# Kernel optimization log

Hardware: AMD Instinct MI355X
Metric: run time of the kernel (lower is better)

## Reference

```python
import jax, jax.numpy as jnp
from jax import lax

D_MODEL = 1024
BATCH = 2
SEQ = 8192
DEPTH = 2
DEC_BATCH = 128
DEC_SEQ = 8
PAST_LEN = 8192

RWKV_HEAD = 64
RWKV_HEADS = D_MODEL // RWKV_HEAD
DECAY_LORA = 64
ICL_LORA = 64
GN_EPS = 64e-5
ATT_HEAD_DIM = 64
ATT_HEADS = D_MODEL // ATT_HEAD_DIM
ATT_KV_HEADS = 4
ATT_GROUP = ATT_HEADS // ATT_KV_HEADS
WINDOW = 128
BLOCK = WINDOW
ATT_SCALE = ATT_HEAD_DIM ** -0.5
NEG = -1e30
N_A = (DEPTH + 1) // 2
N_B = DEPTH // 2
ALPHA = (2 * DEPTH) ** 0.25
BETA = (8 * DEPTH) ** -0.25
LN_EPS = 1e-5


def layer_norm(x, g, b):
    xf = x.astype(jnp.float32)
    mu = jnp.mean(xf, -1, keepdims=True)
    var = jnp.mean(jnp.square(xf - mu), -1, keepdims=True)
    return ((xf - mu) * lax.rsqrt(var + LN_EPS) * g.astype(jnp.float32) + b.astype(jnp.float32)).astype(x.dtype)


def rwkv7_mixer(x, shift_prev, wkv0, mu, w_in, w0, w1, w2, a0, a1, a2, k_k, k_a, r_k, gn_g, gn_b, w_out):
    B, T, D = x.shape
    H, N = RWKV_HEADS, RWKV_HEAD
    f32 = jnp.float32
    x_prev = jnp.concatenate([shift_prev[:, None, :].astype(x.dtype), x[:, :-1]], axis=1)
    xx = x_prev - x
    xs = x[None] + xx[None] * mu[:, None, None, :]
    rkvg = jnp.einsum('pbtd,pde->pbte', xs[:4], w_in)
    r, k, v, g = rkvg[0], rkvg[1], rkvg[2], rkvg[3]
    wl = (w0 + jnp.tanh(xs[4] @ w1) @ w2).astype(f32)
    decay = jnp.exp(-jnp.exp(-jax.nn.softplus(-wl) - 0.5))
    a = jax.nn.sigmoid((a0 + (xs[5] @ a1) @ a2).astype(f32))
    heads = lambda t: t.reshape(B, T, H, N)
    kk = heads(k.astype(f32) * k_k.astype(f32))
    kk = kk / jnp.maximum(jnp.sqrt(jnp.sum(kk * kk, -1, keepdims=True)), 1e-12)
    kf = k.astype(f32) * (1.0 + (a - 1.0) * k_a.astype(f32))
    rh, kh, vh, ah, wh = heads(r.astype(f32)), heads(kf), heads(v.astype(f32)), heads(a), heads(decay)
    seq = (jnp.moveaxis(rh, 1, 0), jnp.moveaxis(wh, 1, 0), jnp.moveaxis(kh, 1, 0),
           jnp.moveaxis(vh, 1, 0), jnp.moveaxis(kk, 1, 0), jnp.moveaxis(kk * ah, 1, 0))

    def step(S, inp):
        r_t, w_t, k_t, v_t, kk_t, b_t = inp
        sa = jnp.einsum('bhvk,bhk->bhv', S, kk_t)
        S = S * w_t[:, :, None, :] - sa[..., None] * b_t[:, :, None, :] + v_t[..., None] * k_t[:, :, None, :]
        return S, jnp.einsum('bhvk,bhk->bhv', S, r_t)

    S_fin, ys = lax.scan(step, wkv0.astype(f32), seq)
    y = jnp.moveaxis(ys, 0, 1)
    m = jnp.mean(y, -1, keepdims=True)
    var = jnp.mean(jnp.square(y - m), -1, keepdims=True)
    y = (y - m) * lax.rsqrt(var + GN_EPS) * gn_g.astype(f32).reshape(H, N) + gn_b.astype(f32).reshape(H, N)
    y = y + jnp.sum(rh * kh * r_k.astype(f32), -1, keepdims=True) * vh
    out = (y.reshape(B, T, D).astype(x.dtype) * jax.nn.silu(g)) @ w_out
    return out, x[:, -1], S_fin.astype(x.dtype)


def swa_project(x, w_in):
    B, T, _ = x.shape
    HQ, HKV = ATT_HEADS * ATT_HEAD_DIM, ATT_KV_HEADS * ATT_HEAD_DIM
    z = x @ w_in
    q = z[..., :HQ].reshape(B, T, ATT_KV_HEADS, ATT_GROUP, ATT_HEAD_DIM)
    k = z[..., HQ:HQ + HKV].reshape(B, T, ATT_KV_HEADS, ATT_HEAD_DIM)
    v = z[..., HQ + HKV:HQ + 2 * HKV].reshape(B, T, ATT_KV_HEADS, ATT_HEAD_DIM)
    gate = z[..., HQ + 2 * HKV:]
    return q, k, v, gate


def alibi_slopes():
    h = jnp.arange(1, ATT_HEADS + 1, dtype=jnp.float32)
    return jnp.exp2(-8.0 * h / ATT_HEADS).reshape(ATT_KV_HEADS, ATT_GROUP)


def window_attend(q, k, v, q_pos, k_pos, sinks):
    s = jnp.einsum('bnqhgd,bnshd->bnhgqs', q, k, preferred_element_type=jnp.float32) * ATT_SCALE
    dist = q_pos[:, :, None] - k_pos[:, None, :]
    live = (dist >= 0) & (dist < WINDOW) & (k_pos[:, None, :] >= 0)
    s = s - alibi_slopes()[None, None, :, :, None, None] * dist.astype(jnp.float32)[None, :, None, None]
    s = jnp.where(live[None, :, None, None], s, NEG)
    sink = jnp.broadcast_to(sinks.astype(jnp.float32).reshape(ATT_KV_HEADS, ATT_GROUP)[None, None, :, :, None, None],
                            s.shape[:-1] + (1,))
    p = jax.nn.softmax(jnp.concatenate([s, sink], -1), axis=-1)[..., :-1]
    return jnp.einsum('bnhgqs,bnshd->bnqhgd', p.astype(v.dtype), v)


def swa_prompt(x, w_in, sinks, w_out):
    B, T, _ = x.shape
    nb = T // BLOCK
    q, k, v, gate = swa_project(x, w_in)
    qb = q.reshape(B, nb, BLOCK, ATT_KV_HEADS, ATT_GROUP, ATT_HEAD_DIM)
    kb = k.reshape(B, nb, BLOCK, ATT_KV_HEADS, ATT_HEAD_DIM)
    vb = v.reshape(B, nb, BLOCK, ATT_KV_HEADS, ATT_HEAD_DIM)
    band = lambda t: jnp.concatenate([jnp.concatenate([jnp.zeros_like(t[:, :1]), t[:, :-1]], 1), t], 2)
    pos = jnp.arange(T, dtype=jnp.int32).reshape(nb, BLOCK)
    k_pos = jnp.concatenate([pos - BLOCK, pos], 1)
    o = window_attend(qb, band(kb), band(vb), pos, k_pos, sinks).reshape(B, T, -1)
    out = (o * jax.nn.silu(gate)) @ w_out
    keep = min(WINDOW, T)
    return out, k[:, T - keep:], v[:, T - keep:]


def swa_sample(x, buf_k, buf_v, w_in, sinks, w_out):
    B, T, _ = x.shape
    wb = buf_k.shape[1]
    q, k, v, gate = swa_project(x, w_in)
    keys = jnp.concatenate([buf_k.astype(k.dtype), k], 1)
    vals = jnp.concatenate([buf_v.astype(v.dtype), v], 1)
    q_pos = PAST_LEN + jnp.arange(T, dtype=jnp.int32)
    k_pos = jnp.concatenate([PAST_LEN - wb + jnp.arange(wb, dtype=jnp.int32), q_pos])
    o = window_attend(q[:, None], keys[:, None], vals[:, None], q_pos[None], k_pos[None], sinks)[:, 0]
    out = (o.reshape(B, T, -1) * jax.nn.silu(gate)) @ w_out
    return out, keys[:, T:], vals[:, T:]


def setup_inputs(seed: int = 0) -> dict:
    key = jax.random.key(seed)
    ks = jax.random.split(key, 26)
    f32 = jnp.float32
    D, H, N = D_MODEL, RWKV_HEADS, RWKV_HEAD
    HQ, HKV = ATT_HEADS * ATT_HEAD_DIM, ATT_KV_HEADS * ATT_HEAD_DIM
    wb = min(WINDOW, PAST_LEN)
    nrm = lambda k, shape, s: s * jax.random.normal(k, shape, f32)
    att_cols = jnp.concatenate([jnp.ones((HQ + HKV,), f32), jnp.full((HKV,), BETA, f32), jnp.ones((HQ,), f32)])
    return {
        'x_prompt': nrm(ks[0], (BATCH, SEQ, D), 1.0),
        'x_sample': nrm(ks[1], (DEC_BATCH, DEC_SEQ, D), 1.0),
        'state_wkv': nrm(ks[2], (N_A, DEC_BATCH, H, N, N), 0.3),
        'state_shift': nrm(ks[3], (N_A, DEC_BATCH, D), 1.0),
        'cache_win_k': nrm(ks[4], (N_B, DEC_BATCH, wb, ATT_KV_HEADS, ATT_HEAD_DIM), 1.0),
        'cache_win_v': nrm(ks[5], (N_B, DEC_BATCH, wb, ATT_KV_HEADS, ATT_HEAD_DIM), 1.0),
        'ln_g': 1.0 + nrm(ks[6], (DEPTH, D), 0.05),
        'ln_b': nrm(ks[7], (DEPTH, D), 0.02),
        'rwkv_mu': jax.random.uniform(ks[8], (N_A, 6, D), f32),
        'rwkv_w_in': nrm(ks[9], (N_A, 4, D, D), D ** -0.5) * jnp.array([1.0, 1.0, BETA, 1.0], f32)[None, :, None, None],
        'rwkv_w0': jax.random.uniform(ks[10], (N_A, D), f32, -6.0, 1.0),
        'rwkv_w1': nrm(ks[11], (N_A, D, DECAY_LORA), D ** -0.5),
        'rwkv_w2': nrm(ks[12], (N_A, DECAY_LORA, D), 0.5 * DECAY_LORA ** -0.5),
        'rwkv_a0': nrm(ks[13], (N_A, D), 0.3),
        'rwkv_a1': nrm(ks[14], (N_A, D, ICL_LORA), D ** -0.5),
        'rwkv_a2': nrm(ks[15], (N_A, ICL_LORA, D), 0.5 * ICL_LORA ** -0.5),
        'rwkv_k_k': 0.85 + nrm(ks[16], (N_A, D), 0.05),
        'rwkv_k_a': 1.0 + nrm(ks[17], (N_A, D), 0.05),
        'rwkv_r_k': nrm(ks[18], (N_A, H, N), 0.1),
        'rwkv_gn_g': 1.0 + nrm(ks[19], (N_A, D), 0.05),
        'rwkv_gn_b': nrm(ks[20], (N_A, D), 0.02),
        'rwkv_w_out': nrm(ks[21], (N_A, D, D), BETA * D ** -0.5),
        'att_w_in': nrm(ks[22], (N_B, D, 2 * HQ + 2 * HKV), D ** -0.5) * att_cols,
        'att_sinks': nrm(ks[23], (N_B, ATT_HEADS), 1.0),
        'att_w_out': nrm(ks[24], (N_B, HQ, D), BETA * HQ ** -0.5),
    }


def reference(x_prompt, x_sample, state_wkv, state_shift, cache_win_k, cache_win_v, ln_g, ln_b,
              rwkv_mu, rwkv_w_in, rwkv_w0, rwkv_w1, rwkv_w2, rwkv_a0, rwkv_a1, rwkv_a2, rwkv_k_k,
              rwkv_k_a, rwkv_r_k, rwkv_gn_g, rwkv_gn_b, rwkv_w_out, att_w_in, att_sinks, att_w_out):
    xp, xs = x_prompt, x_sample
    bp = xp.shape[0]
    wkv_p, sh_p, wk_p, wv_p = [], [], [], []
    wkv_s, sh_s, wk_s, wv_s = [], [], [], []
    for i in range(DEPTH):
        j = i // 2
        if i % 2 == 0:
            prm = (rwkv_mu[j], rwkv_w_in[j], rwkv_w0[j], rwkv_w1[j], rwkv_w2[j], rwkv_a0[j], rwkv_a1[j],
                   rwkv_a2[j], rwkv_k_k[j], rwkv_k_a[j], rwkv_r_k[j], rwkv_gn_g[j], rwkv_gn_b[j], rwkv_w_out[j])
            zero_shift = jnp.zeros((bp, D_MODEL), xp.dtype)
            zero_wkv = jnp.zeros((bp, RWKV_HEADS, RWKV_HEAD, RWKV_HEAD), xp.dtype)
            dp, shp, Sp = rwkv7_mixer(xp, zero_shift, zero_wkv, *prm)
            ds, shs, Ss = rwkv7_mixer(xs, state_shift[j], state_wkv[j], *prm)
            wkv_p.append(Sp); sh_p.append(shp); wkv_s.append(Ss); sh_s.append(shs)
        else:
            dp, kp, vp = swa_prompt(xp, att_w_in[j], att_sinks[j], att_w_out[j])
            ds, ksn, vsn = swa_sample(xs, cache_win_k[j], cache_win_v[j], att_w_in[j], att_sinks[j], att_w_out[j])
            wk_p.append(kp); wv_p.append(vp); wk_s.append(ksn); wv_s.append(vsn)
        xp = layer_norm(ALPHA * xp + dp, ln_g[i], ln_b[i])
        xs = layer_norm(ALPHA * xs + ds, ln_g[i], ln_b[i])
    new_wkv_prompt = jnp.stack(wkv_p)
    new_shift_prompt = jnp.stack(sh_p)
    new_win_k_prompt = jnp.stack(wk_p)
    new_win_v_prompt = jnp.stack(wv_p)
    new_wkv_sample = jnp.stack(wkv_s)
    new_shift_sample = jnp.stack(sh_s)
    new_win_k_sample = jnp.stack(wk_s)
    new_win_v_sample = jnp.stack(wv_s)
    return (xp, xs, new_wkv_prompt, new_shift_prompt, new_win_k_prompt, new_win_v_prompt,
            new_wkv_sample, new_shift_sample, new_win_k_sample, new_win_v_sample)
```

## Files before the change

kernel.hip:

```cpp
#include <hip/hip_runtime.h>
#include <hip/hip_cooperative_groups.h>
#include <stdint.h>
#include <cstdio>
namespace cg = cooperative_groups;

#ifndef PHMASK
#define PHMASK 0xFFF
#endif
#ifndef PROBE
#define PROBE 0
#endif
#ifndef REPMASK
#define REPMASK 0
#endif
#ifndef MULTI_LAUNCH
#define MULTI_LAUNCH 0
#endif

typedef unsigned short bf16_t;
typedef _Float16 f16_t;
typedef __attribute__((ext_vector_type(8))) short bf16x8;
typedef __attribute__((ext_vector_type(4))) float f32x4;
typedef __attribute__((ext_vector_type(4))) unsigned u32x4;

// ... 52 lines not shown
__device__ __forceinline__ float quad_sum(float x) {
  x += __builtin_bit_cast(float, __builtin_amdgcn_update_dpp(0, __builtin_bit_cast(int, x), 0xB1, 0xF, 0xF, true));
  x += __builtin_bit_cast(float, __builtin_amdgcn_update_dpp(0, __builtin_bit_cast(int, x), 0x4E, 0xF, 0xF, true));
  return x;
}
__device__ __forceinline__ float sigmoidf_(float x) { return 1.f / (1.f + __expf(-x)); }
__device__ __forceinline__ const float* xin_row(const Params& P, int m) {
  return (m < NPR) ? (P.x_prompt + (size_t)m * DM) : (P.x_sample + (size_t)(m - NPR) * DM);
}

#define XB_TMO      128
#define XB_XCNT(j)  (256  + 64 * (j))
#define XB_XSUB(j)  (1280 + 64 * (j))
#define XB_XGEN(j)  (2304 + 64 * (j))
#define XB_TOP      3328
#define XB_TOPGEN   3392
#define XCD_BAR_WORDS 3456
#define XB_SPIN_CAP (1u << 22)
#define LAS __attribute__((address_space(3)))
__device__ __forceinline__ unsigned xb_ld(unsigned* p) { return __hip_atomic_load(p, __ATOMIC_RELAXED, __HIP_MEMORY_SCOPE_AGENT); }
__device__ __forceinline__ unsigned xb_add(unsigned* p, unsigned v) { return __hip_atomic_fetch_add(p, v, __ATOMIC_RELAXED, __HIP_MEMORY_SCOPE_AGENT); }
__device__ __forceinline__ unsigned xb_xcc_id() { return (unsigned)__builtin_amdgcn_s_getreg((3 << 11) | 20) & 0xFu; }
#define XB_SPIN(cond, bar) do { unsigned _sp = 0; while (cond) { __builtin_amdgcn_s_sleep(1); \
    if ((++_sp & 255u) == 0u) { if (xb_ld(&(bar)[XB_TMO])) break; if (_sp > XB_SPIN_CAP) { atomicAdd(&(bar)[XB_TMO], 1u); break; } } } } while (0)
struct XcdBarrier { unsigned* bar; unsigned x; volatile LAS unsigned* st; };
__device__ __forceinline__ XcdBarrier xcd_barrier_post(unsigned* bar, volatile LAS unsigned* st) {
  XcdBarrier b; b.bar = bar; b.x = xb_xcc_id(); b.st = st;
  if (threadIdx.x == 0) (void)xb_add(&bar[XB_XCNT(b.x)], 1u);
  return b;
}
__device__ __forceinline__ void xcd_barrier_complete(unsigned* bar, unsigned x, unsigned& nloc, unsigned& nx) {
  const unsigned G = gridDim.x * gridDim.y * gridDim.z;
  unsigned sum, cnt, mine, sp = 0u;
  for (;;) {
    sum = 0u; cnt = 0u; mine = 0u;
#pragma unroll
    for (unsigned j = 0; j < 16; ++j) { const unsigned c = xb_ld(&bar[XB_XCNT(j)]); sum += c; cnt += (c > 0u) ? 1u : 0u; mine = (j == x) ? c : mine; }
    if (sum == G) break;
    __builtin_amdgcn_s_sleep(1);
    if ((++sp & 255u) == 0u) { if (xb_ld(&bar[XB_TMO])) break; if (sp > XB_SPIN_CAP) { atomicAdd(&bar[XB_TMO], 1u); break; } }
  }
  nloc = mine > 0u ? mine : 1u; nx = cnt > 0u ? cnt : 1u;
}
__device__ __forceinline__ void xcd_barrier(const XcdBarrier& b) {
  asm volatile("s_waitcnt vmcnt(0)" ::: "memory");
  __syncthreads();
  if (threadIdx.x == 0) {
    unsigned* bar = b.bar;
    __builtin_amdgcn_s_waitcnt(0);
    unsigned nloc = b.st[0], nx = b.st[1];
    if (nloc == 0u) { xcd_barrier_complete(bar, b.x, nloc, nx); b.st[0] = nloc; b.st[1] = nx; }
    const unsigned old = xb_add(&bar[XB_XSUB(b.x)], 1u);
    const unsigned gen = old / nloc;
    if (old + 1u == (gen + 1u) * nloc) {
      __builtin_amdgcn_fence(__ATOMIC_RELEASE, "agent");
      asm volatile("s_waitcnt vmcnt(0)" ::: "memory");
      const unsigned og = xb_add(&bar[XB_TOP], 1u);
      const unsigned tg = og / nx;
      if (og + 1u == (tg + 1u) * nx) xb_add(&bar[XB_TOPGEN], 1u);
      else XB_SPIN(xb_ld(&bar[XB_TOPGEN]) == tg, bar);
      __builtin_amdgcn_fence(__ATOMIC_ACQUIRE, "agent");
      xb_add(&bar[XB_XGEN(b.x)], 1u);
      asm volatile("s_waitcnt vmcnt(0)" ::: "memory");
    } else {
      XB_SPIN(xb_ld(&bar[XB_XGEN(b.x)]) == gen, bar);
      __builtin_amdgcn_fence(__ATOMIC_ACQUIRE, "agent");
      asm volatile("s_waitcnt vmcnt(0)" ::: "memory");
    }
  }
  __syncthreads();
}

__device__ __forceinline__ unsigned short f2h_bits(float f) { const _Float16 h = (_Float16)f; return __builtin_bit_cast(unsigned short, h); }
__device__ __forceinline__ unsigned pack2h(float a, float b) { return (unsigned)f2h_bits(a) | ((unsigned)f2h_bits(b) << 16); }
__device__ __forceinline__ void transpose_tile(const float* __restrict__ src, int ld, int k0, int n0, bf16_t* __restrict__ dst, int ldd, float* tile, bool half = false) {
  const int t = threadIdx.x;
  {
    const int n = t & 63, kq = t >> 6;
#pragma unroll 4
    for (int i = 0; i < 16; i++) { const int k = i * 4 + kq; tile[k * 65 + n] = src[(size_t)(k0 + k) * ld + n0 + n]; }
  }
  __syncthreads();
  {
    const int k = t & 63, nq = t >> 6;
#pragma unroll 4
    for (int i = 0; i < 16; i++) { const int n2 = i * 4 + nq; const float v_ = tile[k * 65 + n2]; dst[(size_t)(n0 + n2) * ldd + k0 + k] = half ? f2h_bits(v_) : f2bf(v_); }
  }
  __syncthreads();
}

__device__ __forceinline__ void phase_prep(const Params& P, unsigned char* smem, int bid, int nb) {
  float* tile = (float*)smem;
  const int t = threadIdx.x;
  const int NITEMS = 2242 + 4352 + 130;
  for (int id = bid; id < NITEMS; id += nb) {
    if (id < 1024) { const int p = id >> 8, r = id & 255; transpose_tile(P.w_in + (size_t)p * DM * DM, DM, (r >> 4) * 64, (r & 15) * 64, P.WtIn0 + (size_t)p * DM * DM, DM, tile, true); }
    else if (id < 1040) transpose_tile(P.w1, 64, (id - 1024) * 64, 0, P.WtIn0 + (size_t)4096 * DM, DM, tile, true);
    else if (id < 1056) transpose_tile(P.a1, 64, (id - 1040) * 64, 0, P.WtIn0 + (size_t)4224 * DM, DM, tile, true);
    else if (id < 1072) transpose_tile(P.w2, DM, 0, (id - 1056) * 64, P.W2t, 64, tile);
    else if (id < 1088) transpose_tile(P.a2, DM, 0, (id - 1072) * 64, P.A2t, 64, tile);
    else if (id < 1344) { const int r = id - 1088; transpose_tile(P.w_out, DM, (r >> 4) * 64, (r & 15) * 64, P.WtOut0, DM, tile); }
    else if (id < 1984) { const int r = id - 1344; transpose_tile(P.att_w_in, 2560, (r / 40) * 64, (r % 40) * 64, P.WtIn1, DM, tile); }
    else if (id < 2240) { const int r = id - 1984; transpose_tile(P.att_w_out, DM, (r >> 4) * 64, (r & 15) * 64, P.WtOut1, DM, tile); }
    else if (id < 2242) {
      uint4* z = (uint4*)(P.WtIn0 + (size_t)(id == 2240 ? 4160 : 4288) * DM);
      for (int i = t; i < 8192; i += 256) z[i] = make_uint4(0, 0, 0, 0);
      if (id == 2240) for (int i = t; i < 6 * DM; i += 256) P.MU16[i] = f2h_bits(P.mu[i]);
    } else if (id < 2242 + 4352) {
      const int it = id - 2242;
#pragma unroll
      for (int q = 0; q < 4; q++) {
        const int m = it * 4 + q;
        const float4 x = ((const float4*)xin_row(P, m))[t];
        float4 pv = make_float4(0.f, 0.f, 0.f, 0.f);
        if (m < NPR) { if ((m & (TP - 1)) != 0) pv = ((const float4*)xin_row(P, m - 1))[t]; }
        else { const int ms = m - NPR; if ((ms & 7) != 0) pv = ((const float4*)xin_row(P, m - 1))[t]; else pv = ((const float4*)(P.state_shift + (size_t)(ms >> 3) * DM))[t]; }
        uint2 xb, xxb;
        xb.x = pack2h(x.x, x.y); xb.y = pack2h(x.z, x.w);
        xxb.x = pack2h(pv.x - x.x, pv.y - x.y); xxb.y = pack2h(pv.z - x.z, pv.w - x.w);
        ((uint2*)(P.XB + (size_t)m * DM))[t] = xb;
        ((uint2*)(P.XXB + (size_t)m * DM))[t] = xxb;
      }
    } else {
      const int r = id - (2242 + 4352);
      if (r < 2) ((float4*)(P.out + OUT_SH_P + (size_t)r * DM))[t] = ((const float4*)(P.x_prompt + ((size_t)r * TP + TP - 1) * DM))[t];
      else { const int b = r - 2; ((float4*)(P.out + OUT_SH_S + (size_t)b * DM))[t] = ((const float4*)(P.x_sample + ((size_t)b * 8 + 7) * DM))[t]; }
    }
  }
}

#define LDB 48
typedef _Float16 f16x8 __attribute__((ext_vector_type(8)));
typedef _Float16 f16x2 __attribute__((ext_vector_type(2)));
__device__ __forceinline__ unsigned xs16(unsigned x, unsigned d, unsigned m) {
  const f16x2 r = __builtin_elementwise_fma(__builtin_bit_cast(f16x2, d), __builtin_bit_cast(f16x2, m), __builtin_bit_cast(f16x2, x));
  return __builtin_bit_cast(unsigned, r);
}
template <int MODE>
__device__ __forceinline__ void gemm_tile(const Params& P, unsigned char* smem, int mt, int nt) {
  constexpr int KT = (MODE == 2) ? 1 : 16;
  bf16_t* Asb[2]; bf16_t* Bsb[2];
  Asb[0] = (bf16_t*)smem; Bsb[0] = Asb[0] + 128 * LDB; Asb[1] = Bsb[0] + 128 * LDB; Bsb[1] = Asb[1] + 128 * LDB;
  const int t = threadIdx.x, lane = t & 63, w = t >> 6;
  const int wm = w >> 1, wn = w & 1;
  const int g = lane >> 4, lc = lane & 15;
  const int lr = t >> 2, lc4 = t & 3;
  const int m0 = mt * 128, n0 = nt * 128;

  const bf16_t* Ap; const bf16_t* A2p = nullptr; const bf16_t* mup = nullptr; const bf16_t* Bp; int lda, ldb;
  if (MODE == 1) {
    const int p = (nt < 32) ? (nt >> 3) : (4 + (nt - 32));
    Ap = P.XB; A2p = P.XXB; lda = DM; mup = P.MU16 + (size_t)p * DM;
    Bp = P.WtIn0 + (size_t)((nt < 32) ? n0 : (4096 + (nt - 32) * 128)) * DM; ldb = DM;
  } else if (MODE == 2) {
    Ap = (nt < 8) ? P.H1 : P.H2; lda = 64;
    Bp = ((nt < 8) ? P.W2t : P.A2t) + (size_t)((nt & 7) * 128) * 64; ldb = 64;
  } else if (MODE == 3) { Ap = P.Gb; lda = DM; Bp = P.WtOut0 + (size_t)n0 * DM; ldb = DM; }
  else if (MODE == 4 || MODE == 6) { Ap = P.Rb; lda = DM; Bp = P.WtIn1 + (size_t)n0 * DM; ldb = DM; }
  else { Ap = P.Gb; lda = DM; Bp = P.WtOut1 + (size_t)n0 * DM; ldb = DM; }

  f32x4 acc[4][4];
#pragma unroll
  for (int i = 0; i < 4; i++)
#pragma unroll
    for (int j = 0; j < 4; j++) acc[i][j] = (f32x4){0.f, 0.f, 0.f, 0.f};

  u32x4 ra[2][2][2], rb[2][2][2], ra2[2][2][2], rmu[2][2];
  const unsigned voffA = (unsigned)(lr * lda + lc4 * 8) * 2u;
  const unsigned voffB = (unsigned)(lr * ldb + lc4 * 8) * 2u;
  const char* baseA = (const char*)(Ap + (size_t)m0 * lda);
  const char* baseA2 = (const char*)(A2p + (size_t)m0 * lda);
  const char* baseB = (const char*)Bp;
#define LOADH(S_, kt_, H_) do { if ((kt_) < KT) { \
    _Pragma("unroll") for (int ii_ = 0; ii_ < 2; ii_++) { \
      const size_t uo_ = ((size_t)(64 * ii_) * lda + (size_t)(kt_) * 64 + 32 * (H_)) * 2; \
      const size_t uob_ = ((size_t)(64 * ii_) * ldb + (size_t)(kt_) * 64 + 32 * (H_)) * 2; \
      ra[S_][H_][ii_] = *(const u32x4*)(baseA + uo_ + voffA); \
      if (MODE == 1) ra2[S_][H_][ii_] = *(const u32x4*)(baseA2 + uo_ + voffA); \
      rb[S_][H_][ii_] = *(const u32x4*)(baseB + uob_ + voffB); \
    } \
    if (MODE == 1) rmu[S_][H_] = *(const u32x4*)(mup + (kt_) * 64 + 32 * (H_) + lc4 * 8); \
  } } while (0)
#define STOREH(S_, H_, B_) do { \
    _Pragma("unroll") for (int ii_ = 0; ii_ < 2; ii_++) { \
      const int row_ = lr + 64 * ii_; \
      u32x4 av_ = ra[S_][H_][ii_]; \
      if (MODE == 1) { \
        const u32x4 xv_ = ra[S_][H_][ii_], dv_ = ra2[S_][H_][ii_], mv_ = rmu[S_][H_]; \
        av_ = (u32x4){xs16(xv_.x, dv_.x, mv_.x), xs16(xv_.y, dv_.y, mv_.y), xs16(xv_.z, dv_.z, mv_.z), xs16(xv_.w, dv_.w, mv_.w)}; \
      } \
      *(u32x4*)(Asb[B_] + row_ * LDB + lc4 * 8) = av_; \
      *(u32x4*)(Bsb[B_] + row_ * LDB + lc4 * 8) = rb[S_][H_][ii_]; \
    } \
  } while (0)
#define COMPUTE_SUB(B_) do { if (!(MODE == 6 && PROBE == 3)) { \
    bf16x8 af[4], bfr[4]; \
    _Pragma("unroll") for (int i = 0; i < 4; i++) af[i] = *(const bf16x8*)(Bsb[B_] + (wn * 64 + i * 16 + lc) * LDB + g * 8); \
    _Pragma("unroll") for (int j = 0; j < 4; j++) bfr[j] = *(const bf16x8*)(Asb[B_] + (wm * 64 + j * 16 + lc) * LDB + g * 8); \
    _Pragma("unroll") for (int i = 0; i < 4; i++) \
      _Pragma("unroll") for (int j = 0; j < 4; j++) { \
        if (MODE == 1) acc[i][j] = __builtin_amdgcn_mfma_f32_16x16x32_f16(__builtin_bit_cast(f16x8, af[i]), __builtin_bit_cast(f16x8, bfr[j]), acc[i][j], 0, 0, 0); \
        else acc[i][j] = __builtin_amdgcn_mfma_f32_16x16x32_bf16(af[i], bfr[j], acc[i][j], 0, 0, 0); \
      } \
  } } while (0)
  __syncthreads();
  LOADH(0, 0, 0); LOADH(0, 0, 1); LOADH(1, 1, 0); LOADH(1, 1, 1);
  STOREH(0, 0, 0);
  LOADH(0, 2, 0);
  __syncthreads();
  for (int kt = 0; kt < KT; kt += 2) {
    STOREH(0, 1, 1); LOADH(0, kt + 2, 1);
    COMPUTE_SUB(0);
    if (!(MODE == 6 && PROBE == 5)) __syncthreads();
    if (kt + 1 < KT) { STOREH(1, 0, 0); LOADH(1, kt + 3, 0); }
    COMPUTE_SUB(1);
    __syncthreads();
    if (kt + 1 < KT) {
      STOREH(1, 1, 1); LOADH(1, kt + 3, 1);
      COMPUTE_SUB(0);
      if (!(MODE == 6 && PROBE == 5)) __syncthreads();
      if (kt + 2 < KT) { STOREH(0, 0, 0); LOADH(0, kt + 4, 0); }
      COMPUTE_SUB(1);
      __syncthreads();
    }
  }
#pragma unroll
  for (int i = 0; i < 4; i++) {
    const int nl = wn * 64 + i * 16 + 4 * g;
#pragma unroll
    for (int j = 0; j < 4; j++) {
      const int m = m0 + wm * 64 + j * 16 + lc;
      const f32x4 v = acc[i][j];
      if (MODE == 1) {
        if (nt < 32) {
          const int p = nt >> 3, c = (nt & 7) * 128 + nl;
          bf16_t* dst = (p == 0) ? P.Rb : (p == 1) ? P.Kb : (p == 2) ? P.Vb : P.Gb;
          uint2 o; o.x = pack2(v[0], v[1]); o.y = pack2(v[2], v[3]);
          *(uint2*)(dst + (size_t)m * DM + c) = o;
        } else if (nl < 64) {
          uint2 o;
          if (nt == 32) { o.x = pack2(tanhf(v[0]), tanhf(v[1])); o.y = pack2(tanhf(v[2]), tanhf(v[3])); *(uint2*)(P.H1 + (size_t)m * 64 + nl) = o; }
          else { o.x = pack2(v[0], v[1]); o.y = pack2(v[2], v[3]); *(uint2*)(P.H2 + (size_t)m * 64 + nl) = o; }
        }
      } else if (MODE == 2) {
        const int c = (nt & 7) * 128 + nl;
        f16_t o[4];
        if (nt < 8) {
          const float4 w0v = *(const float4*)(P.w0 + c);
          const float ws[4] = {w0v.x, w0v.y, w0v.z, w0v.w};
#pragma unroll
          for (int r = 0; r < 4; r++) o[r] = (f16_t)(sigmoidf_(ws[r] + v[r]) * 0.60653065971f);
          *(uint2*)((f16_t*)P.XB + (size_t)m * DM + c) = *(uint2*)o;
        } else {
          const float4 a0v = *(const float4*)(P.a0 + c);
          const float as_[4] = {a0v.x, a0v.y, a0v.z, a0v.w};
#pragma unroll
          for (int r = 0; r < 4; r++) o[r] = (f16_t)sigmoidf_(as_[r] + v[r]);
          *(uint2*)((f16_t*)P.XXB + (size_t)m * DM + c) = *(uint2*)o;
        }
      } else if (MODE == 3 || MODE == 5) {
        const int c = n0 + nl;
        float4 res;
        if (MODE == 3) res = *(const float4*)(xin_row(P, m) + c);
        else res = *(const float4*)(P.out + OUT_Y + (size_t)m * DM + c);
        float4 o = make_float4(v[0] + ALPHA_F * res.x, v[1] + ALPHA_F * res.y, v[2] + ALPHA_F * res.z, v[3] + ALPHA_F * res.w);
        *(float4*)(P.out + OUT_Y + (size_t)m * DM + c) = o;
      } else if (MODE == 6) {
        uint2 o; o.x = pack2(v[0], v[1]); o.y = pack2(v[2], v[3]);
        *(uint2*)(P.XB + (size_t)(m & 4095) * DM + ((n0 + nl) & 1023)) = o;
      } else if (MODE == 4) {
        uint2 o; o.x = pack2(v[0], v[1]); o.y = pack2(v[2], v[3]);
        if (nt < 8) { *(uint2*)(P.Kb + (size_t)m * DM + n0 + nl) = o; }
        else if (nt >= 12) { *(uint2*)(P.Vb + (size_t)m * DM + (nt - 12) * 128 + nl) = o; }
        else {
          const bool isk = nt < 10;
          const int ck = (nt & 1) * 128 + nl;
          bf16_t* K1 = P.XB; bf16_t* V1 = P.XB + (size_t)NTOK * 256; bf16_t* VT1 = P.XB + (size_t)NTOK * 512;
          *(uint2*)((isk ? K1 : V1) + (size_t)m * 256 + ck) = o;
          const float4 fo = make_float4(v[0], v[1], v[2], v[3]);
          if (m < NPR) {
            const int b = m >> 13, tt = m & (TP - 1);
            if (!isk) {
              const int hk = ck >> 6, d = ck & 63;
              bf16_t* vt = VT1 + ((size_t)((b * 4 + hk) * 64 + d)) * TP + tt;
              vt[0] = f2bf(v[0]); vt[TP] = f2bf(v[1]); vt[2 * TP] = f2bf(v[2]); vt[3 * TP] = f2bf(v[3]);
            }
            if (tt >= TP - 128) *(float4*)(P.out + (isk ? OUT_WK_P : OUT_WV_P) + ((size_t)(b * 128 + tt - (TP - 128))) * 256 + ck) = fo;
          } else {
            const int ms = m - NPR, b = ms >> 3, tt = ms & 7;
            *(float4*)(P.out + (isk ? OUT_WK_S : OUT_WV_S) + ((size_t)(b * 128 + 120 + tt)) * 256 + ck) = fo;
          }
        }
      }
    }
  }
}
template <int MODE>
__device__ __forceinline__ void gemm_phase(const Params& P, unsigned char* smem, int bid, int nb) {
  constexpr int NT = (MODE == 1) ? 34 : (MODE == 2) ? 16 : (MODE == 4 || MODE == 6) ? 20 : 8;
  const int ntiles = 136 * NT;
  for (int tile = bid; tile < ntiles; tile += nb) gemm_tile<MODE>(P, smem, tile % 136, tile / 136);
}

#define TS 4
#define REC 392
typedef float f32x2 __attribute__((ext_vector_type(2)));
__device__ __forceinline__ f32x2 pkfma(f32x2 a, f32x2 b, f32x2 c) { return __builtin_elementwise_fma(a, b, c); }
#define DPP_ADD(x, ctrl) ((x) + __builtin_bit_cast(float, __builtin_amdgcn_update_dpp(0, __builtin_bit_cast(int, (x)), (ctrl), 0xF, 0xF, true)))
__device__ __forceinline__ float wave_sum_fast(float x) {
  x = DPP_ADD(x, 0xB1); x = DPP_ADD(x, 0x4E); x = DPP_ADD(x, 0x141); x = DPP_ADD(x, 0x140);
  const int xi = __builtin_bit_cast(int, x);
  const float t0 = __builtin_bit_cast(float, __builtin_amdgcn_readlane(xi, 0)), t1 = __builtin_bit_cast(float, __builtin_amdgcn_readlane(xi, 16));
  const float t2 = __builtin_bit_cast(float, __builtin_amdgcn_readlane(xi, 32)), t3 = __builtin_bit_cast(float, __builtin_amdgcn_readlane(xi, 48));
  return (t0 + t1) + (t2 + t3);
}
#define LD8(dst, ptr) do { _Pragma("unroll") for (int j4_ = 0; j4_ < 4; j4_++) { const f32x4 v_ = *(const f32x4*)((ptr) + 4 * j4_); \
    dst[2 * j4_] = (f32x2){v_[0], v_[1]}; dst[2 * j4_ + 1] = (f32x2){v_[2], v_[3]}; } } while (0)

template <int INIT  , bool USEV, bool WRITEY>
__device__ __forceinline__ void scan_unit(const Params& P, float* ws, int lane, int tok0, int nsteps, int h, const float* init_ptr, float* fin) {
  const int rq = lane >> 2, q = lane & 3;
  f32x2 s[4][8];
#pragma unroll
  for (int i = 0; i < 4; i++)
#pragma unroll
    for (int j = 0; j < 8; j++) {
      if (INIT == 1) s[i][j] = (f32x2){((rq + 16 * i) == (16 * q + 2 * j)) ? 1.f : 0.f, ((rq + 16 * i) == (16 * q + 2 * j + 1)) ? 1.f : 0.f};
      else s[i][j] = (f32x2){0.f, 0.f};
    }
  if (INIT == 2) {
#pragma unroll
    for (int i = 0; i < 4; i++) LD8(s[i], init_ptr + (size_t)(rq + 16 * i) * 64 + 16 * q);
  }
  const int c = h * 64 + lane;
  const float kkc = P.k_k[c], kac = P.k_a[c], rkc = P.r_k[c];
  const int crow = h * 64 + rq + 16 * q;
  const float gng = P.gn_g[crow], gnb = P.gn_b[crow];
  const f16_t* EW = (const f16_t*)P.XB;
  const f16_t* AA = (const f16_t*)P.XXB;

  bf16_t rk[TS], rv[TS], rr[TS]; f16_t ra_[TS], re_[TS];
#define LOAD_RAW(tb) do { _Pragma("unroll") for (int tt_ = 0; tt_ < TS; tt_++) { const size_t off_ = (size_t)(tok0 + (tb) + tt_) * DM + c; \
    rk[tt_] = P.Kb[off_]; ra_[tt_] = AA[off_]; re_[tt_] = EW[off_]; if (USEV) rv[tt_] = P.Vb[off_]; if (WRITEY) rr[tt_] = P.Rb[off_]; } } while (0)
  LOAD_RAW(0);
  for (int t0 = 0; t0 < nsteps; t0 += TS) {
#pragma unroll
    for (int tt = 0; tt < TS; tt++) {
      const float kraw = bf2f(rk[tt]);
      const float a = (float)ra_[tt];
      const float wd = __expf(-(float)re_[tt]);
      float kkv = kraw * kkc;
      const float ss = wave_sum_fast(kkv * kkv);
      kkv = kkv / fmaxf(sqrtf(ss), 1e-12f);
      const float kf = kraw * (1.f + (a - 1.f) * kac);
      float* rec = ws + tt * REC;
      rec[lane] = kkv; rec[64 + lane] = wd; rec[128 + lane] = kf; rec[192 + lane] = kkv * a;
      if (WRITEY) {
        const float r = bf2f(rr[tt]);
        rec[256 + lane] = r;
        const float bonus = wave_sum_fast(r * kf * rkc);
        if (lane == 0) rec[384] = bonus;
      }
      if (USEV) rec[320 + lane] = bf2f(rv[tt]);
    }
    __builtin_amdgcn_wave_barrier();
    asm volatile("s_waitcnt lgkmcnt(0)" ::: "memory");
    if (t0 + TS < nsteps) LOAD_RAW(t0 + TS);
#pragma unroll 1
    for (int tt = 0; tt < TS; tt++) {
      const float* rec = ws + tt * REC;
      f32x2 o2[8];
      LD8(o2, rec + 16 * q);
      f32x2 nsa2[4];
      {
        f32x2 acc[4];
#pragma unroll
        for (int i = 0; i < 4; i++) acc[i] = s[i][0] * o2[0];
#pragma unroll
        for (int j = 1; j < 8; j++)
#pragma unroll
          for (int i = 0; i < 4; i++) acc[i] = pkfma(s[i][j], o2[j], acc[i]);
#pragma unroll
        for (int i = 0; i < 4; i++) { const float t = -quad_sum(acc[i][0] + acc[i][1]); nsa2[i] = (f32x2){t, t}; }
      }
      float vv[4];
      if (USEV) {
#pragma unroll
        for (int i = 0; i < 4; i++) vv[i] = rec[320 + rq + 16 * i];
      }
      f32x2 w2[8], b2[8];
      LD8(w2, rec + 64 + 16 * q);
      LD8(b2, rec + 192 + 16 * q);
      if (USEV) {
        LD8(o2, rec + 128 + 16 * q);
#pragma unroll
        for (int i = 0; i < 4; i++) {
          const f32x2 vv2 = (f32x2){vv[i], vv[i]};
          f32x2 tq[8];
#pragma unroll
          for (int j = 0; j < 8; j++) tq[j] = nsa2[i] * b2[j];
#pragma unroll
          for (int j = 0; j < 8; j++) tq[j] = pkfma(vv2, o2[j], tq[j]);
#pragma unroll
          for (int j = 0; j < 8; j++) s[i][j] = pkfma(s[i][j], w2[j], tq[j]);
        }
      } else {
#pragma unroll
        for (int i = 0; i < 4; i++) {
          f32x2 tq[8];
#pragma unroll
          for (int j = 0; j < 8; j++) tq[j] = nsa2[i] * b2[j];
#pragma unroll
          for (int j = 0; j < 8; j++) s[i][j] = pkfma(s[i][j], w2[j], tq[j]);
        }
      }
      if (WRITEY) {
        LD8(o2, rec + 256 + 16 * q);
        float y[4];
        {
          f32x2 acc[4];
#pragma unroll
          for (int i = 0; i < 4; i++) acc[i] = s[i][0] * o2[0];
#pragma unroll
          for (int j = 1; j < 8; j++)
#pragma unroll
            for (int i = 0; i < 4; i++) acc[i] = pkfma(s[i][j], o2[j], acc[i]);
#pragma unroll
          for (int i = 0; i < 4; i++) y[i] = quad_sum(acc[i][0] + acc[i][1]);
        }
        const float ysel = (q == 0) ? y[0] : (q == 1) ? y[1] : (q == 2) ? y[2] : y[3];
        const float vsel = (q == 0) ? vv[0] : (q == 1) ? vv[1] : (q == 2) ? vv[2] : vv[3];
        const float mean = wave_sum_fast(ysel) * (1.f / 64.f);
        const float ex2 = wave_sum_fast(ysel * ysel) * (1.f / 64.f);
        const float var = fmaxf(ex2 - mean * mean, 0.f);
        float yo = (ysel - mean) * rsqrtf(var + 64e-5f) * gng + gnb + rec[384] * vsel;
        const size_t off = (size_t)(tok0 + t0 + tt) * DM + crow;
        const float gt = bf2f(P.Gb[off]);
        yo *= gt * sigmoidf_(gt);
        P.Gb[off] = f2bf(yo);
      }
    }
    __builtin_amdgcn_wave_barrier();
    asm volatile("s_waitcnt lgkmcnt(0)" ::: "memory");
  }
  if (fin) {
#pragma unroll
    for (int i = 0; i < 4; i++)
#pragma unroll
      for (int j4 = 0; j4 < 4; j4++)
        *(f32x4*)(fin + (size_t)(rq + 16 * i) * 64 + 16 * q + 4 * j4) = (f32x4){s[i][2 * j4][0], s[i][2 * j4][1], s[i][2 * j4 + 1][0], s[i][2 * j4 + 1][1]};
  }
}

__device__ __forceinline__ void phase_scan1(const Params& P, unsigned char* smem, int bid, int nb) {
  const int lane = threadIdx.x & 63, w = threadIdx.x >> 6;
  float* ws = (float*)smem + w * (TS * REC);
  float* Ploc = P.out + OUT_WK_S;
  float* Sloc = P.out + OUT_WV_S;
  const int total = NBH * (NC - 1) * 2;
  for (int u = w * nb + bid; u < total; u += 4 * nb) {
    const int kind = u & 1, rest = u >> 1;
    const int c = rest % (NC - 1), bh = rest / (NC - 1);
    const int tok0 = (bh >> 4) * TP + c * CL, h = bh & 15;
    float* fin = (kind ? Ploc : Sloc) + (size_t)(bh * (NC - 1) + c) * 4096;
    if (kind) scan_unit<1, false, false>(P, ws, lane, tok0, CL, h, nullptr, fin);
    else scan_unit<0, true, false>(P, ws, lane, tok0, CL, h, nullptr, fin);
  }
}
__device__ __forceinline__ void phase_scan2(const Params& P, unsigned char* smem, int bid, int nb) {
  const int lane = threadIdx.x & 63, w = threadIdx.x >> 6;
  float* ws = (float*)smem + w * 256;
  float* Ploc = P.out + OUT_WK_S;
  float* Sloc = P.out + OUT_WV_S;
  for (int item = bid; item < NBH * 4; item += nb) {
    const int bh = item >> 2, row0 = (item & 3) * 16 + w * 4;
    float s[4];
    {
      const float* S0 = Sloc + (size_t)(bh * (NC - 1)) * 4096;
#pragma unroll
      for (int r = 0; r < 4; r++) s[r] = S0[(row0 + r) * 64 + lane];
    }
    for (int c = 1; c < NC - 1; c++) {
      const float* Pc = Ploc + (size_t)(bh * (NC - 1) + c) * 4096;
      float* Sc = Sloc + (size_t)(bh * (NC - 1) + c) * 4096;
      float acc[4];
#pragma unroll
      for (int r = 0; r < 4; r++) { acc[r] = Sc[(row0 + r) * 64 + lane]; ws[r * 64 + lane] = s[r]; }
      __builtin_amdgcn_wave_barrier();
      asm volatile("s_waitcnt lgkmcnt(0)" ::: "memory");
#pragma unroll 1
      for (int hf = 0; hf < 2; hf++) {
        float p[32];
#pragma unroll
        for (int i = 0; i < 32; i++) p[i] = Pc[(hf * 32 + i) * 64 + lane];
#pragma unroll
        for (int r = 0; r < 4; r++) {
#pragma unroll
          for (int i4 = 0; i4 < 8; i4++) {
            const float4 sv = *(const float4*)(ws + r * 64 + hf * 32 + 4 * i4);
            acc[r] = fmaf(sv.x, p[4 * i4], acc[r]); acc[r] = fmaf(sv.y, p[4 * i4 + 1], acc[r]);
            acc[r] = fmaf(sv.z, p[4 * i4 + 2], acc[r]); acc[r] = fmaf(sv.w, p[4 * i4 + 3], acc[r]);
          }
        }
      }
      __builtin_amdgcn_wave_barrier();
      asm volatile("s_waitcnt lgkmcnt(0)" ::: "memory");
#pragma unroll
      for (int r = 0; r < 4; r++) { s[r] = acc[r]; Sc[(row0 + r) * 64 + lane] = acc[r]; }
    }
  }
}
__device__ __forceinline__ void phase_scan3(const Params& P, unsigned char* smem, int bid, int nb) {
  const int lane = threadIdx.x & 63, w = threadIdx.x >> 6;
  float* ws = (float*)smem + w * (TS * REC);
  float* Sloc = P.out + OUT_WV_S;
  const int hb = nb >> 1;
  if (bid < hb) {
    for (int u = w * hb + bid; u < NBH * NC; u += 4 * hb) {
      const int bh = u >> 5, c = u & 31;
      const int tok0 = (bh >> 4) * TP + c * CL, h = bh & 15;
      const float* ip = (c > 0) ? (Sloc + (size_t)(bh * (NC - 1) + c - 1) * 4096) : nullptr;
      float* fin = (c == NC - 1) ? (P.out + OUT_WKV_P + (size_t)bh * 4096) : nullptr;
      if (c > 0) scan_unit<2, true, true>(P, ws, lane, tok0, CL, h, ip, fin);
      else scan_unit<0, true, true>(P, ws, lane, tok0, CL, h, ip, fin);
    }
  } else {
    for (int sb = w * (nb - hb) + (bid - hb); sb < 2048; sb += 4 * (nb - hb))
      scan_unit<2, true, true>(P, ws, lane, NPR + (sb >> 4) * 8, 8, sb & 15, P.state_wkv + (size_t)sb * 4096, P.out + OUT_WKV_S + (size_t)sb * 4096);
  }
}

__device__ __forceinline__ void phase_ln(const Params& P, int layer, int bid, int nb) {
  const int lane = threadIdx.x & 63, w = threadIdx.x >> 6;
  const float* gg = P.ln_g + layer * DM; const float* bb = P.ln_b + layer * DM;
  for (int tok = bid * 4 + w; tok < NTOK; tok += nb * 4) {
    f32x4* row = (f32x4*)(P.out + OUT_Y + (size_t)tok * DM);
    f32x4 v[4];
    float sum = 0.f;
#pragma unroll
    for (int i = 0; i < 4; i++) { v[i] = row[lane + 64 * i]; sum += v[i][0] + v[i][1] + v[i][2] + v[i][3]; }
    const float mean = wave_sum(sum) * (1.f / 1024.f);
    float sq = 0.f;
#pragma unroll
    for (int i = 0; i < 4; i++) { v[i] -= mean; sq += v[i][0] * v[i][0] + v[i][1] * v[i][1] + v[i][2] * v[i][2] + v[i][3] * v[i][3]; }
    const float rs = rsqrtf(wave_sum(sq) * (1.f / 1024.f) + 1e-5f);
#pragma unroll
    for (int i = 0; i < 4; i++) {
      const f32x4 g4 = ((const f32x4*)gg)[lane + 64 * i], b4 = ((const f32x4*)bb)[lane + 64 * i];
      const f32x4 o = v[i] * rs * g4 + b4;
      row[lane + 64 * i] = o;
      if (layer == 0) { uint2 ob; ob.x = pack2(o[0], o[1]); ob.y = pack2(o[2], o[3]); ((uint2*)(P.Rb + (size_t)tok * DM))[lane + 64 * i] = ob; }
    }
  }
}

__device__ __forceinline__ void attn_prompt_item(const Params& P, unsigned char* smem, int item) {
  const int qh = item & 1, hk = (item >> 1) & 3, n = (item >> 3) & 63, b = item >> 9;
  bf16_t* Ks = (bf16_t*)smem;
  bf16_t* Vs = Ks + 192 * 72;
  const bf16_t* K1 = P.XB; const bf16_t* VT1 = P.XB + (size_t)NTOK * 512;
  const bf16_t* Q1 = P.Kb; const bf16_t* G1 = P.Vb; bf16_t* AO = P.Gb;
  const int t = threadIdx.x, lane = t & 63, w = t >> 6;
  const int g = lane >> 4, lc = lane & 15;
  const int pos0 = (n - 1) * 128 + 64 * qh;
  __syncthreads();
#pragma unroll
  for (int i = 0; i < 6; i++) {
    const int idx = t + 256 * i; const int row = idx >> 3, ch = idx & 7; const int pos = pos0 + row;
    uint4 v = make_uint4(0, 0, 0, 0);
    if (pos >= 0) v = *(const uint4*)(K1 + ((size_t)(b * TP + pos)) * 256 + hk * 64 + ch * 8);
    *(uint4*)(Ks + row * 72 + ch * 8) = v;
  }
#pragma unroll
  for (int i = 0; i < 6; i++) {
    const int idx = t + 256 * i; const int d = idx / 24, ch = idx % 24; const int pos = pos0 + ch * 8;
    uint4 v = make_uint4(0, 0, 0, 0);
    if (pos >= 0) v = *(const uint4*)(VT1 + ((size_t)((b * 4 + hk) * 64 + d)) * TP + pos);
    *(uint4*)(Vs + d * 200 + ch * 8) = v;
  }
  __syncthreads();
  const int h = hk * 4 + w;
  const float slope = exp2f(-0.5f * (float)(h + 1));
  const float sink = P.att_sinks[h];
  for (int sb = 0; sb < 2; sb++) {
    const int i0 = 64 * qh + 32 * sb;
    const int tokb = b * TP + n * 128 + i0;
    bf16x8 qf[2][2];
#pragma unroll
    for (int nn = 0; nn < 2; nn++)
#pragma unroll
      for (int ks = 0; ks < 2; ks++) qf[nn][ks] = *(const bf16x8*)(Q1 + (size_t)(tokb + 16 * nn + lc) * DM + h * 64 + ks * 32 + g * 8);
    float mrun[2] = {sink, sink}, lrun[2] = {1.f, 1.f};
    f32x4 O[4][2];
#pragma unroll
    for (int dm = 0; dm < 4; dm++) { O[dm][0] = (f32x4){0.f, 0.f, 0.f, 0.f}; O[dm][1] = (f32x4){0.f, 0.f, 0.f, 0.f}; }
    for (int kt = 0; kt < 3; kt++) {
      if (n == 0 && (qh + kt) < 2) continue;
      f32x4 S[4][2];
#pragma unroll
      for (int mm = 0; mm < 4; mm++) { S[mm][0] = (f32x4){0.f, 0.f, 0.f, 0.f}; S[mm][1] = (f32x4){0.f, 0.f, 0.f, 0.f}; }
#pragma unroll
      for (int ks = 0; ks < 2; ks++)
#pragma unroll
        for (int mm = 0; mm < 4; mm++) {
          const bf16x8 kf = *(const bf16x8*)(Ks + (kt * 64 + mm * 16 + lc) * 72 + ks * 32 + g * 8);
          S[mm][0] = __builtin_amdgcn_mfma_f32_16x16x32_bf16(kf, qf[0][ks], S[mm][0], 0, 0, 0);
          S[mm][1] = __builtin_amdgcn_mfma_f32_16x16x32_bf16(kf, qf[1][ks], S[mm][1], 0, 0, 0);
        }
#pragma unroll
      for (int nn = 0; nn < 2; nn++) {
        const int qi = i0 + 16 * nn + lc;
        float mx = mrun[nn];
#pragma unroll
        for (int mm = 0; mm < 4; mm++)
#pragma unroll
          for (int r = 0; r < 4; r++) {
            const int j = 64 * (qh + kt) + 16 * mm + 4 * g + r;
            const int dist = 128 + qi - j;
            const bool live = (dist >= 0) && (dist < 128);
            const float sv = live ? (S[mm][nn][r] * 0.125f - slope * (float)dist) : -1e30f;
            S[mm][nn][r] = sv; mx = fmaxf(mx, sv);
          }
        mx = fmaxf(mx, __shfl_xor(mx, 16)); mx = fmaxf(mx, __shfl_xor(mx, 32));
        const float corr = __expf(mrun[nn] - mx); mrun[nn] = mx;
        float sum = 0.f;
#pragma unroll
        for (int mm = 0; mm < 4; mm++)
#pragma unroll
          for (int r = 0; r < 4; r++) { const float pp = __expf(S[mm][nn][r] - mx); S[mm][nn][r] = pp; sum += pp; }
        sum += __shfl_xor(sum, 16); sum += __shfl_xor(sum, 32);
        lrun[nn] = lrun[nn] * corr + sum;
#pragma unroll
        for (int dm = 0; dm < 4; dm++) { O[dm][nn][0] *= corr; O[dm][nn][1] *= corr; O[dm][nn][2] *= corr; O[dm][nn][3] *= corr; }
      }
#pragma unroll
      for (int k2 = 0; k2 < 2; k2++) {
        bf16x8 pf[2];
#pragma unroll
        for (int nn = 0; nn < 2; nn++) {
          const unsigned u0 = pack2(S[2 * k2][nn][0], S[2 * k2][nn][1]), u1 = pack2(S[2 * k2][nn][2], S[2 * k2][nn][3]);
          const unsigned u2 = pack2(S[2 * k2 + 1][nn][0], S[2 * k2 + 1][nn][1]), u3 = pack2(S[2 * k2 + 1][nn][2], S[2 * k2 + 1][nn][3]);
          const uint4 uu = make_uint4(u0, u1, u2, u3);
          pf[nn] = *(const bf16x8*)&uu;
        }
#pragma unroll
        for (int dm = 0; dm < 4; dm++) {
          const bf16_t* vb = Vs + (dm * 16 + lc) * 200 + kt * 64 + k2 * 32 + 4 * g;
          const uint2 lo = *(const uint2*)vb, hi = *(const uint2*)(vb + 16);
          const uint4 uu = make_uint4(lo.x, lo.y, hi.x, hi.y);
          const bf16x8 vf = *(const bf16x8*)&uu;
          O[dm][0] = __builtin_amdgcn_mfma_f32_16x16x32_bf16(vf, pf[0], O[dm][0], 0, 0, 0);
          O[dm][1] = __builtin_amdgcn_mfma_f32_16x16x32_bf16(vf, pf[1], O[dm][1], 0, 0, 0);
        }
      }
    }
#pragma unroll
    for (int nn = 0; nn < 2; nn++) {
      const float inv = 1.f / lrun[nn];
      const size_t tok = (size_t)(tokb + 16 * nn + lc);
#pragma unroll
      for (int dm = 0; dm < 4; dm++) {
        const int d = dm * 16 + 4 * g;
        const uint2 gv = *(const uint2*)(G1 + tok * DM + h * 64 + d);
        const float g0 = __uint_as_float(gv.x << 16), g1 = __uint_as_float(gv.x & 0xffff0000u);
        const float g2 = __uint_as_float(gv.y << 16), g3 = __uint_as_float(gv.y & 0xffff0000u);
        uint2 o;
        o.x = pack2(O[dm][nn][0] * inv * g0 * sigmoidf_(g0), O[dm][nn][1] * inv * g1 * sigmoidf_(g1));
        o.y = pack2(O[dm][nn][2] * inv * g2 * sigmoidf_(g2), O[dm][nn][3] * inv * g3 * sigmoidf_(g3));
        *(uint2*)(AO + tok * DM + h * 64 + d) = o;
      }
    }
  }
}

__device__ __forceinline__ void attn_sample_item(const Params& P, unsigned char* smem, int item) {
  const int b = item >> 2, hk = item & 3;
  const int t = threadIdx.x, lane = t & 63, w = t >> 6;
  float* kv = (float*)smem;
  float* qs = kv + 136 * 65 + w * 512;
  float* ps = kv + 136 * 65 + 2048 + w * (8 * 136);
  const bf16_t* K1 = P.XB; const bf16_t* V1 = P.XB + (size_t)NTOK * 256;
  const bf16_t* Q1 = P.Kb; const bf16_t* G1 = P.Vb; bf16_t* AO = P.Gb;
  const int h = hk * 4 + w;
  const float slope = exp2f(-0.5f * (float)(h + 1));
  const float sink = P.att_sinks[h];
  const int tok0 = NPR + b * 8;
  __syncthreads();
#pragma unroll 2
  for (int it = 0; it < 8; it++) {
    const int idx = t + 256 * it; const int row = idx >> 4, c4 = idx & 15;
    const size_t so = ((size_t)(b * 128 + row)) * 256 + hk * 64 + c4 * 4;
    const float4 kx = *(const float4*)(P.cache_k + so);
    const float4 vx = *(const float4*)(P.cache_v + so);
    float* kd = kv + row * 65 + c4 * 4;
    kd[0] = kx.x; kd[1] = kx.y; kd[2] = kx.z; kd[3] = kx.w;
    if (row >= 8) {
      const size_t dofs = ((size_t)(b * 128 + row - 8)) * 256 + hk * 64 + c4 * 4;
      *(float4*)(P.out + OUT_WK_S + dofs) = kx;
      *(float4*)(P.out + OUT_WV_S + dofs) = vx;
    }
  }
#pragma unroll
  for (int it = 0; it < 2; it++) {
    const int idx = t + 256 * it; const int r8 = idx >> 6, d = idx & 63;
    kv[(128 + r8) * 65 + d] = bf2f(K1[(size_t)(tok0 + r8) * 256 + hk * 64 + d]);
  }
#pragma unroll
  for (int i = 0; i < 8; i++) qs[i * 64 + lane] = bf2f(Q1[(size_t)(tok0 + i) * DM + h * 64 + lane]);
  __syncthreads();
  float sc[3][8];
#pragma unroll
  for (int ksel = 0; ksel < 3; ksel++) {
    float acc[8];
#pragma unroll
    for (int i = 0; i < 8; i++) acc[i] = 0.f;
    const float* kr = kv + ((ksel < 2) ? (lane + 64 * ksel) : (128 + (lane & 7))) * 65;
#pragma unroll 2
    for (int d4 = 0; d4 < 16; d4++) {
      const float k0 = kr[4 * d4], k1 = kr[4 * d4 + 1], k2 = kr[4 * d4 + 2], k3 = kr[4 * d4 + 3];
#pragma unroll
      for (int i = 0; i < 8; i++) {
        const float4 qv = *(const float4*)(qs + i * 64 + 4 * d4);
        acc[i] = fmaf(qv.x, k0, acc[i]); acc[i] = fmaf(qv.y, k1, acc[i]); acc[i] = fmaf(qv.z, k2, acc[i]); acc[i] = fmaf(qv.w, k3, acc[i]);
      }
    }
#pragma unroll
    for (int i = 0; i < 8; i++) {
      int dist; bool live;
      if (ksel < 2) { const int j = lane + 64 * ksel; dist = 128 + i - j; live = (j > i); }
      else { dist = i - lane; live = (lane <= i); }
      sc[ksel][i] = live ? (acc[i] * 0.125f - slope * (float)dist) : -1e30f;
    }
  }
#pragma unroll
  for (int i = 0; i < 8; i++) {
    float mx = fmaxf(fmaxf(sc[0][i], sc[1][i]), sc[2][i]);
    mx = fmaxf(wave_max(mx), sink);
    const float p0 = __expf(sc[0][i] - mx), p1 = __expf(sc[1][i] - mx), p2 = __expf(sc[2][i] - mx);
    const float den = wave_sum(p0 + p1 + p2) + __expf(sink - mx);
    const float inv = 1.f / den;
    ps[i * 136 + lane] = p0 * inv; ps[i * 136 + 64 + lane] = p1 * inv;
    if (lane < 8) ps[i * 136 + 128 + lane] = p2 * inv;
  }
  __syncthreads();
#pragma unroll 4
  for (int it = 0; it < 8; it++) {
    const int idx = t + 256 * it; const int row = idx >> 4, c4 = idx & 15;
    *(float4*)(kv + row * 64 + c4 * 4) = *(const float4*)(P.cache_v + ((size_t)(b * 128 + row)) * 256 + hk * 64 + c4 * 4);
  }
#pragma unroll
  for (int it = 0; it < 2; it++) {
    const int idx = t + 256 * it; const int r8 = idx >> 6, d = idx & 63;
    kv[(128 + r8) * 64 + d] = bf2f(V1[(size_t)(tok0 + r8) * 256 + hk * 64 + d]);
  }
  __syncthreads();
  float o[8];
#pragma unroll
  for (int i = 0; i < 8; i++) o[i] = 0.f;
#pragma unroll 2
  for (int j0 = 0; j0 < 136; j0 += 4) {
    const float v0 = kv[(j0) * 64 + lane], v1 = kv[(j0 + 1) * 64 + lane], v2 = kv[(j0 + 2) * 64 + lane], v3 = kv[(j0 + 3) * 64 + lane];
#pragma unroll
    for (int i = 0; i < 8; i++) {
      const float4 pa = *(const float4*)(ps + i * 136 + j0);
      o[i] = fmaf(pa.x, v0, o[i]); o[i] = fmaf(pa.y, v1, o[i]); o[i] = fmaf(pa.z, v2, o[i]); o[i] = fmaf(pa.w, v3, o[i]);
    }
  }
#pragma unroll
  for (int i = 0; i < 8; i++) {
    const size_t off = (size_t)(tok0 + i) * DM + h * 64 + lane;
    const float gt = bf2f(G1[off]);
    AO[off] = f2bf(o[i] * gt * sigmoidf_(gt));
  }
}
__device__ __forceinline__ void phase_attn(const Params& P, unsigned char* smem, int bid, int nb) {
#if PROBE == 7
  for (int item = bid; item < 1024; item += nb) attn_prompt_item(P, smem, item);
#elif PROBE == 8
  for (int item = bid; item < 512; item += nb) attn_sample_item(P, smem, item);
#endif
  for (int item = bid; item < 1024 + 512; item += nb) {
    if (item < 1024) attn_prompt_item(P, smem, item);
    else attn_sample_item(P, smem, item - 1024);
  }
}

#if MULTI_LAUNCH
#define PH_BARRIER(ph)
#else
#define PH_BARRIER(ph) do { if ((ph) + 1 < P.phase_end) xcd_barrier(xb); } while (0)
#endif
#define RUN_PH(ph, call) do { if (P.phase_begin <= (ph) && (ph) < P.phase_end) { if ((REPMASK >> (ph)) & 1) { call; PH_BARRIER(ph); } call; PH_BARRIER(ph); } } while (0)

__global__ void __launch_bounds__(256, 2) fwd_kernel(Params P) {
  __shared__ __attribute__((aligned(16))) unsigned char smem[SMEM_BYTES];
  const int bid = blockIdx.x, nb = gridDim.x;
#if !MULTI_LAUNCH
  __shared__ uint4 xb_words;
  if (threadIdx.x == 0) xb_words = make_uint4(0u, 0u, 0u, 0u);
  __syncthreads();
  XcdBarrier xb = xcd_barrier_post(P.bar, (volatile LAS unsigned*)&xb_words);
#endif
#if (PHMASK >> 0) & 1
  RUN_PH(0, phase_prep(P, smem, bid, nb));
#endif
#if (PHMASK >> 1) & 1
  RUN_PH(1, gemm_phase<1>(P, smem, bid, nb));
#endif
#if (PHMASK >> 2) & 1
  RUN_PH(2, gemm_phase<2>(P, smem, bid, nb));
#endif
#if (PHMASK >> 3) & 1
  RUN_PH(3, phase_scan1(P, smem, bid, nb));
#endif
#if (PHMASK >> 4) & 1
  RUN_PH(4, phase_scan2(P, smem, bid, nb));
#endif
// ... 83 lines not shown
```

Baseline: 1.632 ms.

## Defer per-step decay in RWKV scan via cumulative-decay rescaling over TS-token blocks

```diff
diff --git a/kernel.hip b/kernel.hip
--- a/kernel.hip
+++ b/kernel.hip
@@ -378,7 +378,7 @@
   for (int tile = bid; tile < ntiles; tile += nb) gemm_tile<MODE>(P, smem, tile % 136, tile / 136);
 }
 
-#define TS 4
+#define TS 8
 #define REC 392
 typedef float f32x2 __attribute__((ext_vector_type(2)));
 __device__ __forceinline__ f32x2 pkfma(f32x2 a, f32x2 b, f32x2 c) { return __builtin_elementwise_fma(a, b, c); }
@@ -420,24 +420,31 @@
     rk[tt_] = P.Kb[off_]; ra_[tt_] = AA[off_]; re_[tt_] = EW[off_]; if (USEV) rv[tt_] = P.Vb[off_]; if (WRITEY) rr[tt_] = P.Rb[off_]; } } while (0)
   LOAD_RAW(0);
   for (int t0 = 0; t0 < nsteps; t0 += TS) {
-#pragma unroll
-    for (int tt = 0; tt < TS; tt++) {
-      const float kraw = bf2f(rk[tt]);
-      const float a = (float)ra_[tt];
-      const float wd = __expf(-(float)re_[tt]);
-      float kkv = kraw * kkc;
-      const float ss = wave_sum_fast(kkv * kkv);
-      kkv = kkv / fmaxf(sqrtf(ss), 1e-12f);
-      const float kf = kraw * (1.f + (a - 1.f) * kac);
-      float* rec = ws + tt * REC;
-      rec[lane] = kkv; rec[64 + lane] = wd; rec[128 + lane] = kf; rec[192 + lane] = kkv * a;
-      if (WRITEY) {
-        const float r = bf2f(rr[tt]);
-        rec[256 + lane] = r;
-        const float bonus = wave_sum_fast(r * kf * rkc);
-        if (lane == 0) rec[384] = bonus;
-      }
-      if (USEV) rec[320 + lane] = bf2f(rv[tt]);
+    {
+      float gcum = 1.f;
+#pragma unroll
+      for (int tt = 0; tt < TS; tt++) {
+        const float kraw = bf2f(rk[tt]);
+        const float a = (float)ra_[tt];
+        const float wd = __expf(-(float)re_[tt]);
+        float kkv = kraw * kkc;
+        const float ss = wave_sum_fast(kkv * kkv);
+        kkv = kkv / fmaxf(sqrtf(ss), 1e-12f);
+        const float kf = kraw * (1.f + (a - 1.f) * kac);
+        float* rec = ws + tt * REC;
+        rec[lane] = kkv * gcum;
+        gcum *= wd;
+        const float ginv = 1.f / gcum;
+        rec[128 + lane] = kf * ginv; rec[192 + lane] = kkv * a * ginv;
+        if (WRITEY) {
+          const float r = bf2f(rr[tt]);
+          rec[256 + lane] = r * gcum;
+          const float bonus = wave_sum_fast(r * kf * rkc);
+          if (lane == 0) rec[384] = bonus;
+        }
+        if (USEV) rec[320 + lane] = bf2f(rv[tt]);
+      }
+      ws[TS * REC + lane] = gcum;
     }
     __builtin_amdgcn_wave_barrier();
     asm volatile("s_waitcnt lgkmcnt(0)" ::: "memory");
@@ -464,30 +471,17 @@
 #pragma unroll
         for (int i = 0; i < 4; i++) vv[i] = rec[320 + rq + 16 * i];
       }
-      f32x2 w2[8], b2[8];
-      LD8(w2, rec + 64 + 16 * q);
+      f32x2 b2[8];
       LD8(b2, rec + 192 + 16 * q);
-      if (USEV) {
-        LD8(o2, rec + 128 + 16 * q);
-#pragma unroll
-        for (int i = 0; i < 4; i++) {
+      if (USEV) LD8(o2, rec + 128 + 16 * q);
+#pragma unroll
+      for (int i = 0; i < 4; i++) {
+#pragma unroll
+        for (int j = 0; j < 8; j++) s[i][j] = pkfma(nsa2[i], b2[j], s[i][j]);
+        if (USEV) {
           const f32x2 vv2 = (f32x2){vv[i], vv[i]};
-          f32x2 tq[8];
-#pragma unroll
-          for (int j = 0; j < 8; j++) tq[j] = nsa2[i] * b2[j];
-#pragma unroll
-          for (int j = 0; j < 8; j++) tq[j] = pkfma(vv2, o2[j], tq[j]);
-#pragma unroll
-          for (int j = 0; j < 8; j++) s[i][j] = pkfma(s[i][j], w2[j], tq[j]);
-        }
-      } else {
-#pragma unroll
-        for (int i = 0; i < 4; i++) {
-          f32x2 tq[8];
-#pragma unroll
-          for (int j = 0; j < 8; j++) tq[j] = nsa2[i] * b2[j];
-#pragma unroll
-          for (int j = 0; j < 8; j++) s[i][j] = pkfma(s[i][j], w2[j], tq[j]);
+#pragma unroll
+          for (int j = 0; j < 8; j++) s[i][j] = pkfma(vv2, o2[j], s[i][j]);
         }
       }
       if (WRITEY) {
@@ -516,6 +510,14 @@
         P.Gb[off] = f2bf(yo);
       }
     }
+    {
+      f32x2 ge[8];
+      LD8(ge, ws + TS * REC + 16 * q);
+#pragma unroll
+      for (int i = 0; i < 4; i++)
+#pragma unroll
+        for (int j = 0; j < 8; j++) s[i][j] *= ge[j];
+    }
     __builtin_amdgcn_wave_barrier();
     asm volatile("s_waitcnt lgkmcnt(0)" ::: "memory");
   }
@@ -530,7 +532,7 @@
 
 __device__ __forceinline__ void phase_scan1(const Params& P, unsigned char* smem, int bid, int nb) {
   const int lane = threadIdx.x & 63, w = threadIdx.x >> 6;
-  float* ws = (float*)smem + w * (TS * REC);
+  float* ws = (float*)smem + w * (TS * REC + 64);
   float* Ploc = P.out + OUT_WK_S;
   float* Sloc = P.out + OUT_WV_S;
   const int total = NBH * (NC - 1) * 2;
@@ -588,7 +590,7 @@
 }
 __device__ __forceinline__ void phase_scan3(const Params& P, unsigned char* smem, int bid, int nb) {
   const int lane = threadIdx.x & 63, w = threadIdx.x >> 6;
-  float* ws = (float*)smem + w * (TS * REC);
+  float* ws = (float*)smem + w * (TS * REC + 64);
   float* Sloc = P.out + OUT_WV_S;
   const int hb = nb >> 1;
   if (bid < hb) {
```

New measurement: 1.578 ms. -3.3%, faster.
